# Kernel optimization log

Measured on AMD Instinct MI355X. Metric: run time of the kernel, lower is better.

The kernel has to match this reference:

```python
"""Hybrid bidirectional encoder trunk: DEPTH layers of
  x += 1/2 * SwiGLU(RMSNorm(x))                       (macaron half-step FFN #1)
  x += W_out [ RMSNorm_g(NA heads) || GLA heads ]     (parallel head groups, one combined input projection)
  x += 1/2 * SwiGLU(RMSNorm(x))                       (macaron half-step FFN #2)
followed by a final RMSNorm.
NA heads: 2-D neighbourhood attention over a ROWS x GRID_W token grid, clamped min(8,ROWS) x 16 window,
learned per-head 2-D relative position bias. GLA heads: bidirectional gated linear attention with a
low-rank data-dependent forget gate (one chunked scan per direction, separate gate parameters, summed).
Input x: (BATCH, SEQ, D_MODEL) float32. Output: (BATCH, SEQ, D_MODEL).
"""
import jax, jax.numpy as jnp
from jax import lax
import numpy as np

D_MODEL = 1024
BATCH = 8
SEQ = 4096
DEPTH = 2

GRID_W = 64
WIN_H_MAX = 8
WIN_W = 16
COL_BLOCK = 16
COL_SLAB = 32
NA_HEADS = 8
NA_HEAD_DIM = 64
NA_WIDTH = NA_HEADS * NA_HEAD_DIM
GLA_HEADS = 4
GLA_DK = 64
GLA_DV = 128
GLA_QK_WIDTH = GLA_HEADS * GLA_DK
GLA_V_WIDTH = GLA_HEADS * GLA_DV
GLA_GATE_RANK = 16
GLA_TAU = 16.0
GLA_CHUNK = 64
MIX_WIDTH = NA_WIDTH + GLA_V_WIDTH
IN_SPLITS = (NA_WIDTH, NA_WIDTH, NA_WIDTH,
             GLA_QK_WIDTH, GLA_QK_WIDTH,
             GLA_V_WIDTH, GLA_V_WIDTH,
             GLA_GATE_RANK, GLA_GATE_RANK)
IN_WIDTH = sum(IN_SPLITS)
D_FF = 2816
EPS = 1e-6
NEG_INF = -1e30


def rmsnorm(x, g):
    xf = x.astype(jnp.float32)
    y = xf * lax.rsqrt(jnp.mean(xf * xf, axis=-1, keepdims=True) + EPS)
    return (y * g.astype(jnp.float32)).astype(x.dtype)


def swiglu(h, w_gate, w_up, w_down):
    return (jax.nn.silu(h @ w_gate) * (h @ w_up)) @ w_down


def split_heads(a, n):
    b, s, w = a.shape
    return a.reshape(b, s, n, w // n).transpose(0, 2, 1, 3)


def merge_heads(a):
    b, n, s, d = a.shape
    return a.transpose(0, 2, 1, 3).reshape(b, s, n * d)


def neighbourhood_attention(q, k, v, rpb):
    """q,k,v: [B,H,S,d]; rpb: [H, 2*WIN_H_MAX-1, 2*WIN_W-1]. Returns [B,H,S,d]."""
    B, H, S, d = q.shape
    rows = S // GRID_W
    wh = min(WIN_H_MAX, rows)
    q = q.reshape(B, H, rows, GRID_W, d)
    k = k.reshape(B, H, rows, GRID_W, d)
    v = v.reshape(B, H, rows, GRID_W, d)
    r = np.arange(rows)
    row_start = np.clip(r - wh // 2, 0, rows - wh)
    key_rows = row_start[:, None] + np.arange(wh)[None, :]
    dr = key_rows - r[:, None] + (WIN_H_MAX - 1)
    scale = NA_HEAD_DIM ** -0.5
    outs = []
    for j in range(GRID_W // COL_BLOCK):
        qc = np.arange(j * COL_BLOCK, (j + 1) * COL_BLOCK)
        col_start = np.clip(qc - WIN_W // 2, 0, GRID_W - WIN_W)
        c0 = int(np.clip(j * COL_BLOCK - WIN_W // 2, 0, GRID_W - COL_SLAB))
        kc = c0 + np.arange(COL_SLAB)
        valid = (kc[None, :] >= col_start[:, None]) & (kc[None, :] < col_start[:, None] + WIN_W)
        dc = np.clip(kc[None, :] - qc[:, None] + (WIN_W - 1), 0, 2 * WIN_W - 2)
        qb = q[:, :, :, j * COL_BLOCK:(j + 1) * COL_BLOCK]
        kb = k[:, :, :, c0:c0 + COL_SLAB][:, :, key_rows]
        vb = v[:, :, :, c0:c0 + COL_SLAB][:, :, key_rows]
        s = jnp.einsum('bhrqd,bhrwkd->bhrqwk', qb, kb).astype(jnp.float32) * scale
        bias = rpb[:, dr[:, None, :, None], dc[None, :, None, :]]
        s = s + bias[None].astype(jnp.float32)
        s = jnp.where(valid[:, None, :], s, NEG_INF)
        p = jax.nn.softmax(s.reshape(B, H, rows, COL_BLOCK, wh * COL_SLAB), axis=-1)
        p = p.reshape(B, H, rows, COL_BLOCK, wh, COL_SLAB).astype(v.dtype)
        outs.append(jnp.einsum('bhrqwk,bhrwkd->bhrqd', p, vb))
    o = jnp.concatenate(outs, axis=3)
    return o.reshape(B, H, S, d)


def gla_chunked(q, k, v, g, include_diag):
    """Chunked gated linear attention along axis 2 (one direction).
    q,k,g: [B,H,T,dk] (g = log forget gate <= 0), v: [B,H,T,dv]; float32. Returns [B,H,T,dv]."""
    B, H, T, dk = q.shape
    dv = v.shape[-1]
    n = T // GLA_CHUNK

    def to_chunks(a):
        return jnp.moveaxis(a.reshape(B, H, n, GLA_CHUNK, a.shape[-1]), 2, 0)

    t = np.arange(GLA_CHUNK)
    mask = (t[:, None] >= t[None, :]) if include_diag else (t[:, None] > t[None, :])

    def step(state, inp):
        qi, ki, vi, gi = inp
        b = jnp.cumsum(gi, axis=-2)
        inter = jnp.einsum('bhtd,bhde->bhte', qi * jnp.exp(b), state)
        diff = b[:, :, :, None, :] - b[:, :, None, :, :]
        decay = jnp.exp(jnp.where(mask[:, :, None], diff, -jnp.inf))
        a = jnp.einsum('bhtd,bhsd,bhtsd->bhts', qi, ki, decay)
        intra = jnp.einsum('bhts,bhse->bhte', a, vi)
        b_last = b[:, :, -1:, :]
        state = (jnp.exp(b_last[:, :, 0, :])[..., None] * state
                 + jnp.einsum('bhsd,bhse->bhde', ki * jnp.exp(b_last - b), vi))
        return state, inter + intra

    s0 = jnp.zeros((B, H, dk, dv), jnp.float32)
    _, o = lax.scan(step, s0, (to_chunks(q), to_chunks(k), to_chunks(v), to_chunks(g)))
    return jnp.moveaxis(o, 0, 2).reshape(B, H, T, dv)


def hybrid_layer(x, ffn1_norm, ffn1_wg, ffn1_wu, ffn1_wd, mix_norm, w_in, na_rpb, na_gain,
                 w_gate_f, b_gate_f, w_gate_b, b_gate_b, gla_gain, w_out,
                 ffn2_norm, ffn2_wg, ffn2_wu, ffn2_wd):
    x = x + 0.5 * swiglu(rmsnorm(x, ffn1_norm), ffn1_wg, ffn1_wu, ffn1_wd)

    h = rmsnorm(x, mix_norm)
    proj = h @ w_in
    offsets = list(np.cumsum(IN_SPLITS)[:-1])
    na_q, na_k, na_v, g_q, g_k, g_v, g_r, gf_code, gb_code = jnp.split(proj, offsets, axis=-1)

    na_o = neighbourhood_attention(split_heads(na_q, NA_HEADS), split_heads(na_k, NA_HEADS),
                                   split_heads(na_v, NA_HEADS), na_rpb)
    na_o = rmsnorm(merge_heads(na_o), na_gain)

    f32 = jnp.float32
    qg = split_heads(g_q, GLA_HEADS).astype(f32) * (GLA_DK ** -0.5)
    kg = split_heads(g_k, GLA_HEADS).astype(f32)
    vg = split_heads(g_v, GLA_HEADS).astype(f32)
    log_gf = jax.nn.log_sigmoid((gf_code @ w_gate_f + b_gate_f).astype(f32)) / GLA_TAU
    log_gb = jax.nn.log_sigmoid((gb_code @ w_gate_b + b_gate_b).astype(f32)) / GLA_TAU
    log_gf = split_heads(log_gf, GLA_HEADS)
    log_gb = split_heads(log_gb, GLA_HEADS)
    o_fwd = gla_chunked(qg, kg, vg, log_gf, True)
    flip = lambda a: jnp.flip(a, axis=2)
    o_bwd = flip(gla_chunked(flip(qg), flip(kg), flip(vg), flip(log_gb), False))
    gla_o = rmsnorm(o_fwd + o_bwd, gla_gain).astype(x.dtype)
    gla_o = merge_heads(gla_o) * jax.nn.silu(g_r)

    x = x + jnp.concatenate([na_o, gla_o], axis=-1) @ w_out

    x = x + 0.5 * swiglu(rmsnorm(x, ffn2_norm), ffn2_wg, ffn2_wu, ffn2_wd)
    return x


def setup_inputs(seed: int = 0) -> dict:
    key = jax.random.key(seed)
    ks = iter(jax.random.split(key, 32))
    nrm = lambda shape, s: jax.random.normal(next(ks), shape, jnp.float32) * s
    gain = lambda shape: 1.0 + nrm(shape, 0.02)
    L, D = DEPTH, D_MODEL
    return {
        "x": nrm((BATCH, SEQ, D), 1.0),
        "ffn1_norm": gain((L, D)),
        "ffn1_wg": nrm((L, D, D_FF), D ** -0.5),
        "ffn1_wu": nrm((L, D, D_FF), D ** -0.5),
        "ffn1_wd": nrm((L, D_FF, D), D_FF ** -0.5),
        "mix_norm": gain((L, D)),
        "w_in": nrm((L, D, IN_WIDTH), D ** -0.5),
        "na_rpb": nrm((L, NA_HEADS, 2 * WIN_H_MAX - 1, 2 * WIN_W - 1), 0.1),
        "na_gain": gain((L, NA_WIDTH)),
        "w_gate_f": nrm((L, GLA_GATE_RANK, GLA_QK_WIDTH), GLA_GATE_RANK ** -0.5),
        "b_gate_f": nrm((L, GLA_QK_WIDTH), 0.1),
        "w_gate_b": nrm((L, GLA_GATE_RANK, GLA_QK_WIDTH), GLA_GATE_RANK ** -0.5),
        "b_gate_b": nrm((L, GLA_QK_WIDTH), 0.1),
        "gla_gain": gain((L, GLA_DV)),
        "w_out": nrm((L, MIX_WIDTH, D), MIX_WIDTH ** -0.5),
        "ffn2_norm": gain((L, D)),
        "ffn2_wg": nrm((L, D, D_FF), D ** -0.5),
        "ffn2_wu": nrm((L, D, D_FF), D ** -0.5),
        "ffn2_wd": nrm((L, D_FF, D), D_FF ** -0.5),
        "final_norm": gain((D,)),
    }


def reference(x, ffn1_norm, ffn1_wg, ffn1_wu, ffn1_wd, mix_norm, w_in, na_rpb, na_gain,
              w_gate_f, b_gate_f, w_gate_b, b_gate_b, gla_gain, w_out,
              ffn2_norm, ffn2_wg, ffn2_wu, ffn2_wd, final_norm):
    for l in range(DEPTH):
        x = hybrid_layer(x, ffn1_norm[l], ffn1_wg[l], ffn1_wu[l], ffn1_wd[l], mix_norm[l], w_in[l],
                         na_rpb[l], na_gain[l], w_gate_f[l], b_gate_f[l], w_gate_b[l], b_gate_b[l],
                         gla_gain[l], w_out[l], ffn2_norm[l], ffn2_wg[l], ffn2_wu[l], ffn2_wd[l])
    return rmsnorm(x, final_norm)
```

## Files before the change

### kernel.hip

```cpp
#include <hip/hip_runtime.h>
#include <cstdio>
#include <cstdint>
namespace pg8 {
#define PG8_LAS __attribute__((address_space(3)))
typedef unsigned short bf16_t;
typedef short bf16x8 __attribute__((ext_vector_type(8)));
typedef float f32x4 __attribute__((ext_vector_type(4)));
typedef unsigned u32x4 __attribute__((ext_vector_type(4)));
constexpr int BM = 256, BK = 64, HALF = 128, HTB = HALF * BK * 2  , STAGE_BYTES = 8 * HTB, NXCD = 8, WGM = 8;

__host__ __device__ __forceinline__ int lds_byte(int r, int c) { const int st = (r >> 4) * 2 + (c >> 5), rr = r & 15, cc = c & 31, ob = rr * 64 + cc * 2; return st * 1024 + (ob ^ (((ob >> 9) & 1) << 5)); }
__host__ __device__ __forceinline__ void stage_rc(int b, int& R, int& C) { const int st = b / 1024, sb = b % 1024, swz = sb ^ (((sb >> 9) & 1) << 5); R = (st >> 1) * 16 + swz / 64; C = (st & 1) * 32 + (swz % 64) / 2; }
__host__ __device__ __forceinline__ int perm32(int rho) { const int n = rho >> 4, i = rho & 15; return 8 * (i >> 2) + 4 * n + (i & 3); }

struct Unit { int pm, pn; };
struct Gemm { const bf16_t* A; const bf16_t* Bt; int M, N, K; };

struct StaticOrder {
    int nM, nN, nwg, G, c;
    __host__ __device__ void init(int M, int N, int G_, int c_) { nM = M / BM; nN = N / BM; nwg = nM * nN; G = G_; c = c_; }
    __host__ __device__ bool next(int i, Unit& u) const {
        const long L = (long)i * G + c; if (L >= nwg) return false;
        int wgid = (int)L; { const int q = nwg / NXCD, r = nwg % NXCD, xcd = wgid % NXCD, off = wgid / NXCD; wgid = (xcd < r ? xcd * (q + 1) : r * (q + 1) + (xcd - r) * q) + off; }
        const int nig = WGM * nN, gid = wgid / nig, fm = gid * WGM, gsz = (nM - fm) < WGM ? (nM - fm) : WGM;
        u.pm = fm + ((wgid % nig) % gsz); u.pn = (wgid % nig) / gsz; return true;
    }
    __device__ __forceinline__ void a_ready(const Unit&) const {}
    __device__ __forceinline__ void done(const Unit&) const {}
};

__device__ __forceinline__ unsigned cvt_pk_bf16(float lo, float hi) { unsigned r; asm volatile("v_cvt_pk_bf16_f32 %0, %1, %2" : "=v"(r) : "v"(lo), "v"(hi)); return r; }
typedef float f32x2 __attribute__((ext_vector_type(2)));
template <class Epi, class Sched, bool ALIGN_EPI = false, bool SP2 = false>
__device__ __forceinline__ void gemm_phase(PG8_LAS unsigned char* lds, const Gemm g, const Sched& S, const Epi& E) {
    int tid_ = threadIdx.x; asm volatile("" : "+v"(tid_));
    const int tid = tid_, wid = __builtin_amdgcn_readfirstlane(tid >> 6), lane = tid & 63, wr = wid >> 2, wc = wid & 3, fr = lane & 15, fq = lane >> 4;
    const int K = g.K, nt = K / BK;
    unsigned voffA[2], voffB[2];
#pragma unroll
    for (int i = 0; i < 2; ++i) { int R, C; stage_rc(tid * 16 + i * 8192, R, C); const int Rb = Epi::PERM ? ((R & ~31) + perm32(R & 31)) : R;
        voffA[i] = (unsigned)(R * K + C) * 2u; voffB[i] = (unsigned)(Rb * K + C) * 2u; }
    const size_t kstep = (size_t)(BK * 2);
    const size_t hstep = (size_t)HALF * K * 2;
    const size_t tstep = 2 * hstep;
    const unsigned ldsw = (unsigned)wid * 1024u;
    const int aoff = lds_byte(wr * 64 + fr, fq * 8), boff = lds_byte(wc * 32 + fr, fq * 8);
#define PG8_SA(b, h) (((b) * 2 + (h)) * HTB)
#define PG8_SB(b, h) ((4 + (b) * 2 + (h)) * HTB)
#define PG8_STAGE(bufoff, gbase, voff) do { _Pragma("unroll") for (int _i = 0; _i < 2; ++_i) \
        __builtin_amdgcn_global_load_lds((const unsigned*)((const char*)(gbase) + (voff)[_i]), (PG8_LAS unsigned*)(lds + (bufoff) + ldsw + _i * 8192), 16, 0, 0); } while (0)
#define PG8_LDA(dst, b, h) do { _Pragma("unroll") for (int m = 0; m < 4; ++m) _Pragma("unroll") for (int k = 0; k < 2; ++k) dst[m][k] = *(const PG8_LAS bf16x8*)(lds + PG8_SA(b, h) + aoff + m * 2048 + k * 1024); } while (0)
#define PG8_LDB(dst, b, h) do { _Pragma("unroll") for (int n = 0; n < 2; ++n) _Pragma("unroll") for (int k = 0; k < 2; ++k) dst[n][k] = *(const PG8_LAS bf16x8*)(lds + PG8_SB(b, h) + boff + n * 2048 + k * 1024); } while (0)
#define PG8_MMA(ai, bj, At, Bt) do { __builtin_amdgcn_s_setprio(1); _Pragma("unroll") for (int m = 0; m < 4; ++m) _Pragma("unroll") for (int n = 0; n < 2; ++n) _Pragma("unroll") for (int k = 0; k < 2; ++k) \
        acc[ai][bj][m][n] = __builtin_amdgcn_mfma_f32_16x16x32_bf16(Bt[n][k], At[m][k], acc[ai][bj][m][n], 0, 0, 0); __builtin_amdgcn_s_setprio(0); } while (0)
#define PG8_WAIT_V(n) asm volatile("s_waitcnt vmcnt(" #n ")" ::: "memory")
#define PG8_WAIT_L(n) asm volatile("s_waitcnt lgkmcnt(" #n ")" ::: "memory")
#define PG8_BAR __builtin_amdgcn_s_barrier()
#define PG8_SCHED __builtin_amdgcn_sched_barrier(0)
    Unit cur, nxt; int ui = 0;
    if (!S.next(0, cur)) return;
    f32x4 acc[2][2][4][2];
#pragma unroll
    for (int a = 0; a < 2; ++a)
#pragma unroll
        for (int b = 0; b < 2; ++b)
#pragma unroll
            for (int m = 0; m < 4; ++m)
#pragma unroll
                for (int n = 0; n < 2; ++n) acc[a][b][m][n] = (f32x4){0.f, 0.f, 0.f, 0.f};
    bf16x8 At[4][2], B0[2][2], B1[2][2];
    const char* cA = (const char*)g.A + (size_t)cur.pm * tstep; const char* cB = (const char*)g.Bt + (size_t)cur.pn * tstep;
    S.a_ready(cur);
    if constexpr (SP2) {
        PG8_STAGE(PG8_SB(0, 0), cB, voffB); PG8_STAGE(PG8_SB(0, 1), cB + hstep, voffB); PG8_STAGE(PG8_SA(0, 0), cA, voffA); PG8_STAGE(PG8_SA(0, 1), cA + hstep, voffA);
        if (wr == 1) PG8_BAR;
        PG8_WAIT_V(2); PG8_BAR;
        PG8_STAGE(PG8_SB(1, 0), cB + kstep, voffB); PG8_STAGE(PG8_SA(1, 0), cA + kstep, voffA); PG8_STAGE(PG8_SB(1, 1), cB + hstep + kstep, voffB);
        PG8_WAIT_V(6); PG8_BAR;
    } else {
        PG8_STAGE(PG8_SB(0, 0), cB, voffB); PG8_STAGE(PG8_SA(0, 0), cA, voffA); PG8_STAGE(PG8_SB(0, 1), cB + hstep, voffB); PG8_STAGE(PG8_SA(0, 1), cA + hstep, voffA);
        if (wr == 1) PG8_BAR;
        PG8_WAIT_V(4); PG8_BAR;
        PG8_STAGE(PG8_SB(1, 0), cB + kstep, voffB); PG8_STAGE(PG8_SA(1, 0), cA + kstep, voffA); PG8_STAGE(PG8_SB(1, 1), cB + hstep + kstep, voffB);
        PG8_WAIT_V(6); PG8_BAR;
    }
    for (;;) {
        const bool has_next = S.next(ui + 1, nxt);
        const char* nA = has_next ? (const char*)g.A + (size_t)nxt.pm * tstep : cA; const char* nB = has_next ? (const char*)g.Bt + (size_t)nxt.pn * tstep : cB;
        for (int t = 0; t < nt; t += 2) {
            const bool last = (t == nt - 2);
            const char* a1 = cA + (size_t)(t + 1) * kstep;
            const char* a2 = last ? nA : cA + (size_t)(t + 2) * kstep; const char* b2 = last ? nB : cB + (size_t)(t + 2) * kstep;
            const char* a3 = a2 + kstep; const char* b3 = b2 + kstep;
            if (last && has_next) S.a_ready(nxt);
            if constexpr (SP2) {
            PG8_LDB(B0, 0, 0); PG8_LDB(B1, 0, 1); PG8_SCHED; PG8_LDA(At, 0, 0); PG8_STAGE(PG8_SA(1, 1), a1 + hstep, voffA);
            PG8_WAIT_V(8); PG8_WAIT_L(0); PG8_BAR; PG8_MMA(0, 0, At, B0); PG8_MMA(0, 1, At, B1); PG8_BAR; PG8_SCHED;
            PG8_LDA(At, 0, 1); PG8_STAGE(PG8_SB(0, 0), b2, voffB); PG8_STAGE(PG8_SB(0, 1), b2 + hstep, voffB); PG8_STAGE(PG8_SA(0, 0), a2, voffA);
            PG8_WAIT_V(8); PG8_WAIT_L(0); PG8_BAR; PG8_MMA(1, 0, At, B0); PG8_MMA(1, 1, At, B1); PG8_BAR; PG8_SCHED;
            PG8_LDB(B0, 1, 0); PG8_LDB(B1, 1, 1); PG8_SCHED; PG8_LDA(At, 1, 0); PG8_STAGE(PG8_SA(0, 1), a2 + hstep, voffA);
            PG8_WAIT_V(8); PG8_WAIT_L(0); PG8_BAR; PG8_MMA(0, 0, At, B0); PG8_MMA(0, 1, At, B1); PG8_BAR; PG8_SCHED;
            PG8_LDA(At, 1, 1); PG8_STAGE(PG8_SB(1, 0), b3, voffB); PG8_STAGE(PG8_SB(1, 1), b3 + hstep, voffB); PG8_STAGE(PG8_SA(1, 0), a3, voffA);
            PG8_WAIT_V(8); PG8_WAIT_L(0); PG8_BAR; PG8_MMA(1, 0, At, B0); PG8_MMA(1, 1, At, B1); PG8_BAR; PG8_SCHED;
            } else {
            PG8_LDB(B0, 0, 0); PG8_SCHED; PG8_LDA(At, 0, 0); PG8_STAGE(PG8_SA(1, 1), a1 + hstep, voffA);
            PG8_WAIT_L(8); PG8_BAR; PG8_WAIT_L(0); PG8_MMA(0, 0, At, B0); PG8_BAR; PG8_SCHED;
            PG8_LDB(B1, 0, 1); PG8_STAGE(PG8_SB(0, 0), b2, voffB);
            PG8_BAR; PG8_WAIT_L(0); PG8_MMA(0, 1, At, B1); PG8_BAR;
            PG8_LDA(At, 0, 1); PG8_STAGE(PG8_SA(0, 0), a2, voffA);
            PG8_BAR; PG8_WAIT_L(0); PG8_MMA(1, 0, At, B0); PG8_BAR; PG8_SCHED;
            PG8_STAGE(PG8_SB(0, 1), b2 + hstep, voffB);
            PG8_WAIT_V(6); PG8_BAR; PG8_MMA(1, 1, At, B1); PG8_BAR;
            PG8_LDB(B0, 1, 0); PG8_SCHED; PG8_LDA(At, 1, 0); PG8_STAGE(PG8_SA(0, 1), a2 + hstep, voffA);
            PG8_WAIT_L(8); PG8_BAR; PG8_WAIT_L(0); PG8_MMA(0, 0, At, B0); PG8_BAR; PG8_SCHED;
// ... 302 lines not shown
            for (int dd = 0; dd < 8; ++dd) gl[(dir * 64 + t) * 65 + 8 * dg + dd] = log_sigmoid_f(z[dd]) * (1.0f / 16.0f);
        }
    }
    __syncthreads();
    {
        const int dir = tid >> 8, seg = (tid >> 6) & 3, d = tid & 63;
        float* gp = gl + (dir * 64 + 16 * seg) * 65 + d; float v[16];
#pragma unroll
        for (int tt = 0; tt < 16; ++tt) v[tt] = gp[tt * 65];
        if (dir == 0) {
#pragma unroll
            for (int tt = 1; tt < 16; ++tt) v[tt] += v[tt - 1];
        } else {
#pragma unroll
            for (int tt = 14; tt >= 0; --tt) v[tt] += v[tt + 1];
        }
        tot[(dir * 4 + seg) * 64 + d] = dir == 0 ? v[15] : v[0];
        __syncthreads();
        float off = 0.f;
        if (dir == 0) { for (int s2 = 0; s2 < 4; ++s2) if (s2 < seg) off += tot[s2 * 64 + d]; }
        else { for (int s2 = 0; s2 < 4; ++s2) if (s2 > seg) off += tot[(4 + s2) * 64 + d]; }
#pragma unroll
        for (int tt = 0; tt < 16; ++tt) gp[tt * 65] = v[tt] + off;
    }
    __syncthreads();
    {
        float q[8], k[8];
        q[0] = bflo(qv.x); q[1] = bfhi(qv.x); q[2] = bflo(qv.y); q[3] = bfhi(qv.y); q[4] = bflo(qv.z); q[5] = bfhi(qv.z); q[6] = bflo(qv.w); q[7] = bfhi(qv.w);
        k[0] = bflo(kv.x); k[1] = bfhi(kv.x); k[2] = bflo(kv.y); k[3] = bfhi(kv.y); k[4] = bflo(kv.z); k[5] = bfhi(kv.z); k[6] = bflo(kv.w); k[7] = bfhi(kv.w);
        float qf[8], kf[8], qb[8], kb[8];
#pragma unroll
        for (int dd = 0; dd < 8; ++dd) {
            const int d = 8 * dg + dd;
            const float bf = gl[t * 65 + d], bb = gl[(64 + t) * 65 + d], bfl = gl[63 * 65 + d], bb0 = gl[64 * 65 + d];
            qf[dd] = q[dd] * 0.125f * __expf(bf); kf[dd] = k[dd] * __expf(-bf);
            qb[dd] = q[dd] * 0.125f * __expf(bb); kb[dd] = k[dd] * __expf(-bb);
            T[d * 72 + t] = (bf16)(pk2(k[dd] * __expf(bfl - bf), 0.f) & 0xffffu);
            T[(64 + d) * 72 + t] = (bf16)(pk2(k[dd] * __expf(bb0 - bb), 0.f) & 0xffffu);
        }
        const size_t go = (tok0 + t) * 256 + h * 64 + 8 * dg; const size_t AS = (size_t)M * 256;
        u32x4 w;
        w.x = pk2(qf[0], qf[1]); w.y = pk2(qf[2], qf[3]); w.z = pk2(qf[4], qf[5]); w.w = pk2(qf[6], qf[7]); *(u32x4*)(GP + go) = w;
        w.x = pk2(kf[0], kf[1]); w.y = pk2(kf[2], kf[3]); w.z = pk2(kf[4], kf[5]); w.w = pk2(kf[6], kf[7]); *(u32x4*)(GP + AS + go) = w;
        w.x = pk2(qb[0], qb[1]); w.y = pk2(qb[2], qb[3]); w.z = pk2(qb[4], qb[5]); w.w = pk2(qb[6], qb[7]); *(u32x4*)(GP + 2 * AS + go) = w;
        w.x = pk2(kb[0], kb[1]); w.y = pk2(kb[2], kb[3]); w.z = pk2(kb[4], kb[5]); w.w = pk2(kb[6], kb[7]); *(u32x4*)(GP + 3 * AS + go) = w;
        if (tid < 128) { const int dir = tid >> 6, d = tid & 63; DEC[((size_t)(dir * 32 + bh) * 64 + c) * 64 + d] = __expf(dir ? gl[64 * 65 + d] : gl[63 * 65 + d]); }
    }
    __syncthreads();
#pragma unroll
    for (int i = 0; i < 2; ++i) {
        const int u = tid + 512 * i, dir = u >> 9, d = (u >> 3) & 63, j = u & 7;
        *(u32x4*)(KT + ((size_t)((tok0 >> 3) + j) * 512 + dir * 256 + h * 64 + d) * 8) = *(const u32x4*)(T + (dir * 64 + d) * 72 + 8 * j);
    }
    __syncthreads();
}

DI void gla_scan_item(const Args& A, int item, int wave, int lane) {
    unsigned char* R = WSP() + WS_R;
    const bf16* VT = (const bf16*)(R + R_VT); const bf16* KT = (const bf16*)(R + R_KT); const float* DEC = (const float*)(R + R_DEC); bf16* SBEF = (bf16*)(R + R_SBEF);
    const int es = item & 3, chain = item >> 2, dir = chain >> 5, bh = chain & 31, h = bh & 3, b = bh >> 2;
    const int c = lane & 15, g = lane >> 4, ebl = wave >> 2, db = wave & 3, e0 = 32 * es + 16 * ebl;
    const bf16* kp = KT + ((size_t)(b * 512 + g) * 512 + dir * 256 + h * 64 + 16 * db + c) * 8;
    const bf16* vp = VT + ((size_t)(b * 512 + g) * 1024 + 512 + h * 128 + e0 + c) * 8;
    const float* dp = DEC + (size_t)chain * 64 * 64 + 16 * db + 4 * g;
    bf16* sp = SBEF + ((size_t)chain * 64 * 128 + e0 + c) * 64 + 16 * db + 4 * g;
    f32x4 S = {0.f, 0.f, 0.f, 0.f};
#define SC_CH(n) (dir ? 63 - (n) : (n))
#define SC_LOAD(k, n) do { const int c_ = SC_CH((n) < 63 ? (n) : 63); a0##k = ld16(kp + (size_t)c_ * 32768); a1##k = ld16(kp + (size_t)c_ * 32768 + 16384); b0##k = ld16(vp + (size_t)c_ * 65536); b1##k = ld16(vp + (size_t)c_ * 65536 + 32768); dc##k = *(const f32x4*)(dp + c_ * 64); } while (0)
#define SC_STEP(k, n) do { u32x2 w_; w_.x = pk2(S[0], S[1]); w_.y = pk2(S[2], S[3]); *(u32x2*)(sp + (size_t)SC_CH(n) * 128 * 64) = w_; S = S * dc##k; S = mfma16(a0##k, b0##k, S); S = mfma16(a1##k, b1##k, S); } while (0)
    bf16x8 a00, a10, b00, b10, a01, a11, b01, b11, a02, a12, b02, b12, a03, a13, b03, b13; f32x4 dc0, dc1, dc2, dc3;
    SC_LOAD(0, 0); SC_LOAD(1, 1); SC_LOAD(2, 2); SC_LOAD(3, 3);
#pragma unroll 1
    for (int n = 0; n < 64; n += 4) {
        SC_STEP(0, n); SC_LOAD(0, n + 4);
        SC_STEP(1, n + 1); SC_LOAD(1, n + 5);
        SC_STEP(2, n + 2); SC_LOAD(2, n + 6);
        SC_STEP(3, n + 3); SC_LOAD(3, n + 7);
    }
#undef SC_CH
#undef SC_LOAD
#undef SC_STEP
}

DI void gla_out_item(const Args& A, int l, int item, int tb, int lane) {
    unsigned char* R = WSP() + WS_R;
    const bf16* VT = (const bf16*)(R + R_VT); const bf16* GP = (const bf16*)(R + R_GP); const bf16* SBEF = (const bf16*)(R + R_SBEF); const bf16* GR = (const bf16*)(R + R_GR); bf16* MIX = (bf16*)(R + R_MIX);
    const size_t AS = (size_t)M * 256;
    const int ck = item & 63, bh = item >> 6, h = bh & 3, b = bh >> 2, c = lane & 15, g = lane >> 4;
    const size_t tok0 = (size_t)b * SEQ + ck * 64;
    const size_t qo = (tok0 + 16 * tb + c) * 256 + h * 64 + 8 * g;
    const bf16x8 qf0 = ld16(GP + qo), qf1 = ld16(GP + qo + 32), qb0 = ld16(GP + 2 * AS + qo), qb1 = ld16(GP + 2 * AS + qo + 32);
    bf16x8 kfr[8], kbr[8];
#pragma unroll
    for (int i = 0; i < 8; ++i) {
        const size_t ko = (tok0 + 16 * (i >> 1) + c) * 256 + h * 64 + 8 * g + 32 * (i & 1);
        kfr[i] = ld16(GP + AS + ko); kbr[i] = ld16(GP + 3 * AS + ko);
    }
    const bf16* sf = SBEF + ((size_t)(bh * 64 + ck) * 128 + c) * 64 + 8 * g;
    const bf16* sbk = SBEF + ((size_t)((32 + bh) * 64 + ck) * 128 + c) * 64 + 8 * g;
    const bf16* vt = VT + ((size_t)((tok0 >> 3) + (g >> 1)) * 1024 + 512 + h * 128 + c) * 8 + 4 * (g & 1);
    u32x2 vv[2][8]; bf16x8 sv[2][8];
#define GO_LOAD(buf, eb0) do { _Pragma("unroll") for (int e_ = 0; e_ < 2; ++e_) { const bf16* v_ = vt + 128 * ((eb0) + e_); \
        vv[buf][4 * e_ + 0] = *(const u32x2*)(v_); vv[buf][4 * e_ + 1] = *(const u32x2*)(v_ + 16384); vv[buf][4 * e_ + 2] = *(const u32x2*)(v_ + 32768); vv[buf][4 * e_ + 3] = *(const u32x2*)(v_ + 49152); \
        sv[buf][4 * e_ + 0] = ld16(sf + ((eb0) + e_) * 1024); sv[buf][4 * e_ + 1] = ld16(sf + ((eb0) + e_) * 1024 + 32); sv[buf][4 * e_ + 2] = ld16(sbk + ((eb0) + e_) * 1024); sv[buf][4 * e_ + 3] = ld16(sbk + ((eb0) + e_) * 1024 + 32); } } while (0)
    GO_LOAD(0, 0);
    SCHED_FENCE();
    f32x4 at[4];
#pragma unroll
    for (int sb = 0; sb < 4; ++sb) {
        f32x4 f = {0.f, 0.f, 0.f, 0.f}, bk = {0.f, 0.f, 0.f, 0.f};
        f = mfma16(kfr[2 * sb], qf0, f); f = mfma16(kfr[2 * sb + 1], qf1, f);
        bk = mfma16(kbr[2 * sb], qb0, bk); bk = mfma16(kbr[2 * sb + 1], qb1, bk);
#pragma unroll
        for (int i = 0; i < 4; ++i) at[sb][i] = (16 * sb + 4 * g + i <= 16 * tb + c) ? f[i] : bk[i];
    }
    const bf16x8 p0 = pack8(at[0], at[1]), p1 = pack8(at[2], at[3]);
    SCHED_FENCE();
    f32x4 o[8]; float ss = 0.f;
#pragma unroll
    for (int bp = 0; bp < 4; ++bp) {
        if (bp < 3) GO_LOAD((bp + 1) & 1, 2 * bp + 2);
        SCHED_FENCE();
#pragma unroll
        for (int e = 0; e < 2; ++e) {
            f32x4 acc = {0.f, 0.f, 0.f, 0.f};
            const u32x2 v0 = vv[bp & 1][4 * e], v1 = vv[bp & 1][4 * e + 1], v2 = vv[bp & 1][4 * e + 2], v3 = vv[bp & 1][4 * e + 3];
            u32x4 a0; a0.x = v0.x; a0.y = v0.y; a0.z = v1.x; a0.w = v1.y; u32x4 a1; a1.x = v2.x; a1.y = v2.y; a1.z = v3.x; a1.w = v3.y;
            acc = mfma16(__builtin_bit_cast(bf16x8, a0), p0, acc); acc = mfma16(__builtin_bit_cast(bf16x8, a1), p1, acc);
            acc = mfma16(sv[bp & 1][4 * e], qf0, acc); acc = mfma16(sv[bp & 1][4 * e + 1], qf1, acc);
            acc = mfma16(sv[bp & 1][4 * e + 2], qb0, acc); acc = mfma16(sv[bp & 1][4 * e + 3], qb1, acc);
            o[2 * bp + e] = acc; ss += (acc[0] * acc[0] + acc[1] * acc[1]) + (acc[2] * acc[2] + acc[3] * acc[3]);
        }
        SCHED_FENCE();
    }
#undef GO_LOAD
    ss += __shfl_xor(ss, 16); ss += __shfl_xor(ss, 32);
    const float rstd = rsqrtf(ss * (1.0f / 128.0f) + EPS);
    const float* gain = INP(13) + l * 128 + 4 * g;
    const size_t tok = tok0 + 16 * tb + c;
#pragma unroll
    for (int eb = 0; eb < 8; ++eb) {
        const f32x4 gn = *(const f32x4*)(gain + 16 * eb);
        const u32x2 gr = *(const u32x2*)(GR + tok * 512 + h * 128 + 16 * eb + 4 * g);
        const float r0 = bflo(gr.x), r1 = bfhi(gr.x), r2 = bflo(gr.y), r3 = bfhi(gr.y);
        u32x2 w; w.x = pk2(o[eb][0] * rstd * gn[0] * silu_f(r0), o[eb][1] * rstd * gn[1] * silu_f(r1)); w.y = pk2(o[eb][2] * rstd * gn[2] * silu_f(r2), o[eb][3] * rstd * gn[3] * silu_f(r3));
        *(u32x2*)(MIX + tok * 1024 + 512 + h * 128 + 16 * eb + 4 * g) = w;
    }
}

constexpr int GO_KF = 0, GO_KB = 9216, GO_VT = 18432, GO_SF = 34816, GO_SB = 53248, GO_ITEM = 71680;
struct GoStage { u32x4 r[16]; bf16x8 q[4]; };
DI void go_gload(GoStage& st, int item, int t256, int tb, int lane) {
    unsigned char* R = WSP() + WS_R;
    const bf16* VT = (const bf16*)(R + R_VT); const bf16* GP = (const bf16*)(R + R_GP); const bf16* SBEF = (const bf16*)(R + R_SBEF);
    const size_t AS = (size_t)M * 256;
    const int ck = item & 63, bh = item >> 6, h = bh & 3, b = bh >> 2;
    const size_t tok0 = (size_t)b * SEQ + ck * 64;
#pragma unroll
    for (int j = 0; j < 16; ++j) {
        const int q = t256 + 256 * (j & 3);
        const bf16* src;
        if (j < 2)       { const int qq = t256 + 256 * j;       src = GP + AS + (tok0 + (qq >> 3)) * 256 + h * 64 + (qq & 7) * 8; }
        else if (j < 4)  { const int qq = t256 + 256 * (j - 2); src = GP + 3 * AS + (tok0 + (qq >> 3)) * 256 + h * 64 + (qq & 7) * 8; }
        else if (j < 8)  { src = VT + ((size_t)((tok0 >> 3) + (q >> 7)) * 1024 + 512 + h * 128 + (q & 127)) * 8; }
        else if (j < 12) { src = SBEF + (size_t)(bh * 64 + ck) * 8192 + q * 8; }
        else             { src = SBEF + (size_t)((32 + bh) * 64 + ck) * 8192 + q * 8; }
// ... 349 lines not shown
    }
    __syncthreads();
}

#define XL_SUB(j) (3456 + 64 * (j))
#define XL_GEN(j) (4480 + 64 * (j))
__device__ __forceinline__ void xcd_local_barrier(unsigned* bar, unsigned x, unsigned nloc) {
    asm volatile("s_waitcnt vmcnt(0)" ::: "memory");
    __syncthreads();
    if (threadIdx.x == 0) {
        const unsigned old = xb_add(&bar[XL_SUB(x)], 1u); const unsigned gen = old / nloc;
        if (old + 1u == (gen + 1u) * nloc) xb_add(&bar[XL_GEN(x)], 1u);
        else XB_SPIN(xb_ld(&bar[XL_GEN(x)]) == gen, bar);
        __builtin_amdgcn_fence(__ATOMIC_ACQUIRE, "agent");
        asm volatile("s_waitcnt vmcnt(0)" ::: "memory");
    }
    __syncthreads();
}
#ifndef REP_PRO
#define REP_PRO 1
#define REP_SYNC 1
#define REP_GEMM 1
#define REP_PREP 1
#define REP_SCAN 1
#define REP_OUT 1
#define REP_NA 1
#endif
#define LAUNDER_TID int t_ = threadIdx.x; asm volatile("" : "+v"(t_)); const int tid = t_, lane = t_ & 63, wave = __builtin_amdgcn_readfirstlane(t_ >> 6); (void)tid; (void)lane; (void)wave;
#define GSYNC() do { for (int r_ = 0; r_ < REP_SYNC; ++r_) xcd_barrier(xbar); } while (0)
#define LSYNC() do { for (int r_ = 0; r_ < REP_SYNC; ++r_) { if (xl) xcd_local_barrier(xbar.bar, xbar.x, (unsigned)(G >> 3)); else xcd_barrier(xbar); } } while (0)
__global__ void __launch_bounds__(NWAVES * 64, 2) fwd_megakernel(Args A) {
    extern __shared__ __attribute__((aligned(16))) unsigned char lds[];
    cg::grid_group grid = cg::this_grid();
    const int G = gridDim.x, bx = blockIdx.x;
    LAS unsigned char* ldsg = (LAS unsigned char*)lds;
    unsigned char* ws = WSP(); unsigned char* R = ws + WS_R;
    bf16* XB = (bf16*)(ws + WS_XB); float* SSQ = (float*)(ws + WS_SSQ); float* X = OUTP();
    bf16* H = (bf16*)(R + R_H); bf16* MIX = (bf16*)(R + R_MIX);

    if (threadIdx.x < 16) ((volatile LAS unsigned*)(ldsg + (LDS_BYTES - 128)))[threadIdx.x] = 0u;
    __syncthreads();
    volatile LAS unsigned* ldsw = (volatile LAS unsigned*)(ldsg + (LDS_BYTES - 128));
    XcdBarrier xbar; xbar.bar = (unsigned*)ws; xbar.x = xb_xcc_id(); xbar.st = ldsw;
    if (threadIdx.x == 0) ldsw[4] = xb_add(&xbar.bar[XB_XCNT(xbar.x)], 1u);
    for (int rep = 0; rep < REP_PRO; ++rep) { LAUNDER_TID prologue(A, lds, wave, lane); }
    if (G > (1 << 20)) grid.sync();
    xcd_barrier(xbar);
    if (threadIdx.x == 0) {
        bool ok = (G % 8 == 0);
        for (unsigned j = 0; j < 16; ++j) { const unsigned cn = xb_ld(&xbar.bar[XB_XCNT(j)]); ok = ok && (cn == (j < 8 ? (unsigned)(G / 8) : 0u)); }
        ldsw[5] = ok ? (xbar.x + 8u * ldsw[4]) : (unsigned)bx; ldsw[6] = ok ? 1u : 0u;
    }
    __syncthreads();
    const int vcu = __builtin_amdgcn_readfirstlane((int)ldsw[5]);
    const bool xl = __builtin_amdgcn_readfirstlane((int)ldsw[6]) != 0;
    const int xq = vcu & 7, rk = vcu >> 3, nl = G >> 3;

#pragma unroll 1
    for (int l = 0; l < 2; ++l) {
        unsigned char* wb = ws + WS_W + (size_t)l * WL;
        for (int rep = 0; rep < REP_GEMM; ++rep) {
            pg8::Gemm gm{XB, (const bf16*)(wb + OW_GU1), M, 2 * DFF, DM}; pg8::StaticOrder S; S.init(M, 2 * DFF, G, vcu);
            EpiSwiGLU E{H, SSQ};
            pg8::gemm_phase<EpiSwiGLU, pg8::StaticOrder, true, true>(ldsg, gm, S, E);
        }
        LSYNC();
        for (int rep = 0; rep < REP_GEMM; ++rep) {
            pg8::Gemm gm{H, (const bf16*)(wb + OW_D1), M, DM, DFF}; pg8::StaticOrder S; S.init(M, DM, G, vcu);
            EpiResid E{(l == 0 && rep == 0) ? INP(0) : (const float*)nullptr, XB, SSQ, rep == 0 ? 0.5f : 0.f};
            pg8::gemm_phase<EpiResid, pg8::StaticOrder, true, true>(ldsg, gm, S, E);
        }
        GSYNC();
        for (int rep = 0; rep < REP_GEMM; ++rep) {
            pg8::Gemm gm{XB, (const bf16*)(wb + OW_INA), M, 2304, DM}; pg8::StaticOrder S; S.init(M, 2304, G, vcu);
            EpiProj E{(bf16*)(R + R_QKNA), (bf16*)(R + R_GQK), (bf16*)(R + R_GR), (bf16*)(R + R_CODES), SSQ};
            pg8::gemm_phase<EpiProj, pg8::StaticOrder, true, true>(ldsg, gm, S, E);
            pg8::Gemm gv{(const bf16*)(wb + OW_INB), XB, 1024, M, DM}; pg8::StaticOrder S2; S2.init(1024, M, G, vcu);
            EpiVT E2{(bf16*)(R + R_VT), SSQ};
            pg8::gemm_phase<EpiVT, pg8::StaticOrder, true, true>(ldsg, gv, S2, E2);
        }
        LSYNC();
        for (int rep = 0; rep < REP_PREP; ++rep) { LAUNDER_TID int ph_ = -1; for (int k = xl ? rk : vcu; k < (xl ? 256 : 2048); k += (xl ? nl : G)) { const int it = xl ? ((((xq << 2) | (k >> 6)) << 6) | (k & 63)) : k; const int h_ = (it >> 6) & 3; gla_prep_item(A, l, lds, it, tid, h_ != ph_); ph_ = h_; } }
        LSYNC();
        for (int rep = 0; rep < REP_SCAN; ++rep) { LAUNDER_TID for (int k = xl ? rk : vcu; k < (xl ? 32 : 256); k += (xl ? nl : G)) gla_scan_item(A, xl ? ((((k >> 4) * 32 + xq * 4 + ((k >> 2) & 3)) << 2) | (k & 3)) : k, wave, lane); }
        GSYNC();
        for (int rep = 0; rep < REP_OUT; ++rep) { LAUNDER_TID gla_out_phase(l, lds, tid, wave, lane, xl, xq, xl ? rk : vcu, xl ? 128 : 1024, xl ? nl : G); }
        for (int rep = 0; rep < REP_NA; ++rep) { LAUNDER_TID na_stage_rpb(l, (float*)lds + 512, tid); if (G % 8 == 0) { for (int li = vcu >> 3; li < 64; li += (G >> 3)) na_strip(A, l, (float*)lds, (const float*)lds + 512, ((vcu & 7) << 6) | li, wave, lane); } else { for (int it = vcu; it < 512; it += G) na_strip(A, l, (float*)lds, (const float*)lds + 512, it, wave, lane); } }
        GSYNC();
        for (int rep = 0; rep < REP_GEMM; ++rep) {
            pg8::Gemm gm{MIX, (const bf16*)(wb + OW_OUT), M, DM, DM}; pg8::StaticOrder S; S.init(M, DM, G, vcu);
            EpiResid E{nullptr, XB, SSQ, rep == 0 ? 1.0f : 0.f};
            pg8::gemm_phase<EpiResid, pg8::StaticOrder, true, true>(ldsg, gm, S, E);
        }
        LSYNC();
        for (int rep = 0; rep < REP_GEMM; ++rep) {
            pg8::Gemm gm{XB, (const bf16*)(wb + OW_GU2), M, 2 * DFF, DM}; pg8::StaticOrder S; S.init(M, 2 * DFF, G, vcu);
            EpiSwiGLU E{H, SSQ};
            pg8::gemm_phase<EpiSwiGLU, pg8::StaticOrder, true, true>(ldsg, gm, S, E);
        }
        LSYNC();
        for (int rep = 0; rep < REP_GEMM; ++rep) {
            pg8::Gemm gm{H, (const bf16*)(wb + OW_D2), M, DM, DFF}; pg8::StaticOrder S; S.init(M, DM, G, vcu);
            EpiResid E{nullptr, XB, SSQ, rep == 0 ? 0.5f : 0.f};
            pg8::gemm_phase<EpiResid, pg8::StaticOrder, true, true>(ldsg, gm, S, E);
        }
        LSYNC();
    }
    {
        LAUNDER_TID
        const float* gn = INP(19);
        const int gw = vcu * NWAVES + wave, NGW = G * NWAVES;
        for (int m = xl ? xq * 4096 + rk * NWAVES + wave : gw; m < (xl ? (xq + 1) * 4096 : M); m += (xl ? nl * NWAVES : NGW)) {
            float s = lane < 16 ? SSQ[(size_t)m * 16 + lane] : 0.f; s = wave_sum(s);
            const float rstd = rsqrtf(s * (1.0f / DM) + EPS);
            f32x4* xr = (f32x4*)(X + (size_t)m * DM) + lane; const f32x4* gr = (const f32x4*)gn + lane; const u32x2* xb = (const u32x2*)(XB + (size_t)m * DM) + lane;
#pragma unroll
            for (int j = 0; j < 4; ++j) { const u32x2 bb = xb[64 * j]; const f32x4 v = {bflo(bb.x), bfhi(bb.x), bflo(bb.y), bfhi(bb.y)}; xr[64 * j] = v * rstd * gr[64 * j]; }
        }
    }
}

extern "C" void kernel_launch(void* const* d_in, const int* in_sizes, int n_in, void* d_out, int out_size, void* d_ws, size_t ws_size, hipStream_t stream) {
    static int grid = 0;
    if (grid == 0) {
        if (n_in != 20 || out_size != M * DM || ws_size < WS_END) { fprintf(stderr, "kernel_launch: unexpected shapes / workspace (n_in %d out %d ws %zu need %zu)\n", n_in, out_size, ws_size, (size_t)WS_END); grid = -1; return; }
        int dev = 0, cus = 0, per_cu = 0;
        hipGetDevice(&dev); hipDeviceGetAttribute(&cus, hipDeviceAttributeMultiprocessorCount, dev);
        hipFuncSetAttribute((const void*)fwd_megakernel, hipFuncAttributeMaxDynamicSharedMemorySize, LDS_BYTES);
        hipOccupancyMaxActiveBlocksPerMultiprocessor(&per_cu, (const void*)fwd_megakernel, NWAVES * 64, LDS_BYTES);
        if (per_cu < 1) per_cu = 1;
        grid = cus * per_cu;
        (void)hipGetLastError();
    }
    if (grid < 0) return;
    Args a{};
    for (int i = 0; i < 20; ++i) a.in[i] = (const float*)d_in[i];
    a.out = (float*)d_out; a.ws = (unsigned char*)d_ws;
    if (hipMemsetAsync(d_ws, 0, 32768, stream) != hipSuccess) { fprintf(stderr, "memset failed\n"); return; }
    void* args[] = {&a};
    hipError_t e = hipLaunchCooperativeKernel((const void*)fwd_megakernel, dim3(grid), dim3(NWAVES * 64), args, LDS_BYTES, stream);
    if (e != hipSuccess) fprintf(stderr, "cooperative launch failed: %s (grid %d)\n", hipGetErrorString(e), grid);
}
```

Measured before the change: 3.208 ms.

## Stage GLA scan operands through double-buffered LDS shared across the workgroup

Replaces the per-wave GLA chunk scan, where each wave loaded its own K/V/decay fragments from global memory, with a workgroup-cooperative version. All threads load four chunks at a time into registers, write them to a double-buffered LDS area and prefetch the next batch while the MFMA recurrence runs. Waves then read the shared fragments from LDS, which removes duplicated global loads. The cost is one workgroup barrier per batch of four steps. Separately, the bf16 pack conversion is rewritten from inline asm to __builtin_convertvector so the compiler can schedule it.

New measurement: 3.208 ms (median of 2 runs). Within noise of the previous version (-0.0%).

```diff
diff --git a/kernel.hip b/kernel.hip
--- a/kernel.hip
+++ b/kernel.hip
@@ -29,7 +29,9 @@
     __device__ __forceinline__ void done(const Unit&) const {}
 };
 
-__device__ __forceinline__ unsigned cvt_pk_bf16(float lo, float hi) { unsigned r; asm volatile("v_cvt_pk_bf16_f32 %0, %1, %2" : "=v"(r) : "v"(lo), "v"(hi)); return r; }
+typedef __bf16 bf16x2_cv_t __attribute__((ext_vector_type(2)));
+typedef float f32x2_cv_t __attribute__((ext_vector_type(2)));
+__device__ __forceinline__ unsigned cvt_pk_bf16(float lo, float hi) { const f32x2_cv_t v = {lo, hi}; const bf16x2_cv_t b = __builtin_convertvector(v, bf16x2_cv_t); return __builtin_bit_cast(unsigned, b); }
 typedef float f32x2 __attribute__((ext_vector_type(2)));
 template <class Epi, class Sched, bool ALIGN_EPI = false, bool SP2 = false>
 __device__ __forceinline__ void gemm_phase(PG8_LAS unsigned char* lds, const Gemm g, const Sched& S, const Epi& E) {
@@ -498,6 +500,55 @@
 #undef SC_STEP
 }
 
+constexpr int SC_STEP_B = 12544, SC_BATCH_B = 4 * SC_STEP_B;
+struct ScStage { u32x4 k[4]; u32x4 x[4]; };
+DI void sc_gload(ScStage& st, int item, int batch, int tid) {
+    unsigned char* R = WSP() + WS_R;
+    const bf16* VT = (const bf16*)(R + R_VT); const bf16* KT = (const bf16*)(R + R_KT); const float* DEC = (const float*)(R + R_DEC);
+    const int es = item & 3, chain = item >> 2, dir = chain >> 5, bh = chain & 31, h = bh & 3, b = bh >> 2;
+#pragma unroll
+    for (int s4 = 0; s4 < 4; ++s4) {
+        const int n = 4 * batch + s4, cc = dir ? 63 - n : n;
+        st.k[s4] = *(const u32x4*)(KT + ((size_t)(b * 512 + cc * 8 + (tid >> 6)) * 512 + dir * 256 + h * 64 + (tid & 63)) * 8);
+        if (tid < 256) st.x[s4] = *(const u32x4*)(VT + ((size_t)(b * 512 + cc * 8 + (tid >> 5)) * 1024 + 512 + h * 128 + 32 * es + (tid & 31)) * 8);
+        else if (tid < 272) st.x[s4] = *(const u32x4*)(DEC + ((size_t)chain * 64 + cc) * 64 + (tid - 256) * 4);
+    }
+}
+DI void sc_lwrite(const ScStage& st, unsigned char* buf, int tid) {
+#pragma unroll
+    for (int s4 = 0; s4 < 4; ++s4) {
+        *(u32x4*)(buf + s4 * SC_STEP_B + tid * 16) = st.k[s4];
+        if (tid < 256) *(u32x4*)(buf + s4 * SC_STEP_B + 8192 + tid * 16) = st.x[s4];
+        else if (tid < 272) *(u32x4*)(buf + s4 * SC_STEP_B + 12288 + (tid - 256) * 16) = st.x[s4];
+    }
+}
+DI void gla_scan_item_lds(unsigned char* ldsb, int item, int tid, int wave, int lane) {
+    unsigned char* R = WSP() + WS_R; bf16* SBEF = (bf16*)(R + R_SBEF);
+    const int es = item & 3, chain = item >> 2, dir = chain >> 5;
+    const int c = lane & 15, g = lane >> 4, ebl = wave >> 2, db = wave & 3, e0 = 32 * es + 16 * ebl;
+    bf16* sp = SBEF + ((size_t)chain * 64 * 128 + e0 + c) * 64 + 16 * db + 4 * g;
+    const int ao = g * 1024 + (16 * db + c) * 16, bo = 8192 + g * 512 + (16 * ebl + c) * 16, dco = 12288 + (16 * db + 4 * g) * 4;
+    f32x4 S = {0.f, 0.f, 0.f, 0.f};
+    ScStage st; sc_gload(st, item, 0, tid); sc_lwrite(st, ldsb, tid); sc_gload(st, item, 1, tid);
+    __syncthreads();
+#pragma unroll 1
+    for (int m = 0; m < 16; ++m) {
+        const unsigned char* buf = ldsb + (m & 1) * SC_BATCH_B;
+#pragma unroll
+        for (int s4 = 0; s4 < 4; ++s4) {
+            const int n = 4 * m + s4, cc = dir ? 63 - n : n; const unsigned char* sb = buf + s4 * SC_STEP_B;
+            u32x2 w_; w_.x = pk2(S[0], S[1]); w_.y = pk2(S[2], S[3]); *(u32x2*)(sp + (size_t)cc * 128 * 64) = w_;
+            const f32x4 dc = *(const f32x4*)(sb + dco);
+            S = S * dc;
+            S = mfma16(*(const bf16x8*)(sb + ao), *(const bf16x8*)(sb + bo), S);
+            S = mfma16(*(const bf16x8*)(sb + ao + 4096), *(const bf16x8*)(sb + bo + 2048), S);
+        }
+        if (m < 15) sc_lwrite(st, ldsb + ((m + 1) & 1) * SC_BATCH_B, tid);
+        if (m < 14) sc_gload(st, item, m + 2, tid);
+        __syncthreads();
+    }
+}
+
 DI void gla_out_item(const Args& A, int l, int item, int tb, int lane) {
     unsigned char* R = WSP() + WS_R;
     const bf16* VT = (const bf16*)(R + R_VT); const bf16* GP = (const bf16*)(R + R_GP); const bf16* SBEF = (const bf16*)(R + R_SBEF); const bf16* GR = (const bf16*)(R + R_GR); bf16* MIX = (bf16*)(R + R_MIX);
@@ -1013,7 +1064,7 @@
         LSYNC();
         for (int rep = 0; rep < REP_PREP; ++rep) { LAUNDER_TID int ph_ = -1; for (int k = xl ? rk : vcu; k < (xl ? 256 : 2048); k += (xl ? nl : G)) { const int it = xl ? ((((xq << 2) | (k >> 6)) << 6) | (k & 63)) : k; const int h_ = (it >> 6) & 3; gla_prep_item(A, l, lds, it, tid, h_ != ph_); ph_ = h_; } }
         LSYNC();
-        for (int rep = 0; rep < REP_SCAN; ++rep) { LAUNDER_TID for (int k = xl ? rk : vcu; k < (xl ? 32 : 256); k += (xl ? nl : G)) gla_scan_item(A, xl ? ((((k >> 4) * 32 + xq * 4 + ((k >> 2) & 3)) << 2) | (k & 3)) : k, wave, lane); }
+        for (int rep = 0; rep < REP_SCAN; ++rep) { LAUNDER_TID for (int k = xl ? rk : vcu; k < (xl ? 32 : 256); k += (xl ? nl : G)) gla_scan_item_lds(lds, xl ? ((((k >> 4) * 32 + xq * 4 + ((k >> 2) & 3)) << 2) | (k & 3)) : k, tid, wave, lane); }
         GSYNC();
         for (int rep = 0; rep < REP_OUT; ++rep) { LAUNDER_TID gla_out_phase(l, lds, tid, wave, lane, xl, xq, xl ? rk : vcu, xl ? 128 : 1024, xl ? nl : G); }
         for (int rep = 0; rep < REP_NA; ++rep) { LAUNDER_TID na_stage_rpb(l, (float*)lds + 512, tid); if (G % 8 == 0) { for (int li = vcu >> 3; li < 64; li += (G >> 3)) na_strip(A, l, (float*)lds, (const float*)lds + 512, ((vcu & 7) << 6) | li, wave, lane); } else { for (int it = vcu; it < 512; it += G) na_strip(A, l, (float*)lds, (const float*)lds + 512, it, wave, lane); } }
```
